# Kernel tuning notes

Hardware: AMD Instinct MI355X
Metric: run time of the kernel (lower is better)

The kernel has to match this reference:

```python
import numpy as np
import jax
import jax.numpy as jnp
from jax import lax


D_MODEL = 2048
BATCH = 4
SEQ = 2048
DEPTH = 1

GLA_HEADS = 4
GLA_DK = D_MODEL // 2
GLA_DV = D_MODEL
GLA_HK = GLA_DK // GLA_HEADS
GLA_HV = GLA_DV // GLA_HEADS
GLA_GATE_RANK = 16
GLA_TAU = 16.0
GLA_CHUNK = 64

NSA_HEADS = 16
NSA_KV_HEADS = 4
NSA_GROUP = NSA_HEADS // NSA_KV_HEADS
NSA_HD = D_MODEL // NSA_HEADS
CMP_STRIDE = 16
CMP_LEN = 2 * CMP_STRIDE
CMP_HIDDEN = 256
SLC_BLOCK = 64
SLC_TOPN = 16
WINDOW = 512
NSA_Q_BLOCK = 32

D_FF = ((8 * D_MODEL // 3 + 255) // 256) * 256

IN_SPLIT_SIZES = (GLA_DK, GLA_DK, GLA_DV, GLA_DV, GLA_GATE_RANK,
                  NSA_HEADS * NSA_HD, 6 * NSA_KV_HEADS * NSA_HD, 3 * NSA_HEADS,
                  2 * D_MODEL)
IN_WIDTH = sum(IN_SPLIT_SIZES)

NEG_INF = -1e30
RMS_EPS = 1e-6


def rms_norm(x, g):
    xf = x.astype(jnp.float32)
    y = xf * lax.rsqrt(jnp.mean(xf * xf, axis=-1, keepdims=True) + RMS_EPS)
    return (y * g.astype(jnp.float32)).astype(x.dtype)


def masked_softmax(s, valid):
    s = jnp.where(valid, s.astype(jnp.float32), NEG_INF)
    return jnp.where(valid, jax.nn.softmax(s, axis=-1), 0.0)


def gla_mixer(q, k, v, r, gate_lr, w_gate, b_gate, norm_g):
    B, S, _ = q.shape
    C = GLA_CHUNK
    n = S // C
    H = GLA_HEADS
    f32 = jnp.float32
    log_a = jax.nn.log_sigmoid((gate_lr @ w_gate + b_gate).astype(f32)) / GLA_TAU

    def heads(t, d):
        return t.astype(f32).reshape(B, n, C, H, d).transpose(0, 3, 1, 2, 4)

    qh = heads(q, GLA_HK) * (GLA_HK ** -0.5)
    kh = heads(k, GLA_HK)
    vh = heads(v, GLA_HV)
    b = jnp.cumsum(heads(log_a, GLA_HK), axis=3)
    b_last = b[:, :, :, -1:]
    q_dec = qh * jnp.exp(b)
    k_dec = kh * jnp.exp(-b)
    k_end = kh * jnp.exp(b_last - b)
    causal = jnp.tril(jnp.ones((C, C), dtype=bool))
    attn = jnp.where(causal, jnp.einsum('bhncd,bhnsd->bhncs', q_dec, k_dec), 0.0)
    o_intra = jnp.einsum('bhncs,bhnse->bhnce', attn, vh)

    def step(state, inp):
        q_c, k_c, v_c, decay = inp
        o = jnp.einsum('bhcd,bhde->bhce', q_c, state)
        state = decay[..., None] * state + jnp.einsum('bhcd,bhce->bhde', k_c, v_c)
        return state, o

    xs = (jnp.moveaxis(q_dec, 2, 0), jnp.moveaxis(k_end, 2, 0), jnp.moveaxis(vh, 2, 0),
          jnp.moveaxis(jnp.exp(b_last[:, :, :, 0]), 2, 0))
    state0 = jnp.zeros((B, H, GLA_HK, GLA_HV), f32)
    _, o_inter = lax.scan(step, state0, xs)
    o = o_intra + jnp.moveaxis(o_inter, 0, 2)
    o = o.transpose(0, 2, 3, 1, 4).reshape(B, S, H, GLA_HV)
    o = rms_norm(o, norm_g) * jax.nn.silu(r.astype(f32).reshape(B, S, H, GLA_HV))
    return o.reshape(B, S, GLA_DV).astype(q.dtype)


def compress_blocks(t, pe, w1, w2):
    b, hk, s, hd = t.shape
    chunks = t.reshape(b, hk, s // CMP_STRIDE, CMP_STRIDE, hd)
    blocks = jnp.concatenate([chunks[:, :, :-1], chunks[:, :, 1:]], axis=3) + pe
    flat = blocks.reshape(b, hk, blocks.shape[2], CMP_LEN * hd)
    return jax.nn.silu(flat @ w1) @ w2


def cmp_to_slc_weights(n_cmp, n_slc):
    c0 = np.arange(n_cmp)[:, None] * CMP_STRIDE
    s0 = np.arange(n_slc)[None, :] * SLC_BLOCK
    ov = np.clip(np.minimum(c0 + CMP_LEN, s0 + SLC_BLOCK) - np.maximum(c0, s0), 0, None)
    return jnp.asarray(ov / CMP_LEN, dtype=jnp.float32)


def nsa_mixer(q, kv, gate_logits, pe_k, w_ck1, w_ck2, pe_v, w_cv1, w_cv2):
    B, S, _ = q.shape
    Hk, G, hd, Q = NSA_KV_HEADS, NSA_GROUP, NSA_HD, NSA_Q_BLOCK
    qh = q.reshape(B, S, Hk, G, hd).transpose(0, 2, 3, 1, 4) * (hd ** -0.5)
    kvh = kv.reshape(B, S, 6, Hk, hd).transpose(2, 0, 3, 1, 4)
    k_c_raw, v_c_raw, k_s, v_s, k_w, v_w = (kvh[i] for i in range(6))
    k_cmp = compress_blocks(k_c_raw, pe_k, w_ck1, w_ck2)
    v_cmp = compress_blocks(v_c_raw, pe_v, w_cv1, w_cv2)
    n_cmp = k_cmp.shape[2]
    n_slc = S // SLC_BLOCK
    top_n = min(SLC_TOPN, n_slc)
    m_cs = cmp_to_slc_weights(n_cmp, n_slc)
    cmp_end = jnp.arange(n_cmp) * CMP_STRIDE + CMP_LEN - 1
    blk = jnp.arange(n_slc)
    k_sb = k_s.reshape(B, Hk, n_slc, SLC_BLOCK, hd)
    v_sb = v_s.reshape(B, Hk, n_slc, SLC_BLOCK, hd)
    pad = ((0, 0), (0, 0), (WINDOW, 0), (0, 0))
    k_wp = jnp.pad(k_w, pad)
    v_wp = jnp.pad(v_w, pad)
    gates = jax.nn.sigmoid(gate_logits.astype(jnp.float32)).reshape(B, S, 3, Hk, G).transpose(2, 0, 3, 4, 1)
    gather = jax.vmap(jax.vmap(lambda blocks, idx: blocks[idx]))

    def block(i):
        start = i * Q
        t = start + jnp.arange(Q)
        qb = lax.dynamic_slice_in_dim(qh, start, Q, axis=3)
        s_c = jnp.einsum('bhgqd,bhcd->bhgqc', qb, k_cmp)
        p_c = masked_softmax(s_c, cmp_end[None, :] <= t[:, None])
        o_c = jnp.einsum('bhgqc,bhcd->bhgqd', p_c, v_cmp)
        imp = jnp.einsum('bhgqc,cn->bhqn', p_c, m_cs)
        cur = t[:, None] // SLC_BLOCK
        forced = (blk[None, :] == 0) | (blk[None, :] == cur) | (blk[None, :] == cur - 1)
        imp = jnp.where(forced, jnp.inf, imp)
        imp = jnp.where(blk[None, :] * SLC_BLOCK <= t[:, None], imp, -jnp.inf)
        _, idx = lax.top_k(imp, top_n)
        k_sel = gather(k_sb, idx)
        v_sel = gather(v_sb, idx)
        pos = idx[..., None] * SLC_BLOCK + jnp.arange(SLC_BLOCK)
        valid_sel = (pos <= t[:, None, None])[:, :, None].reshape(B, Hk, 1, Q, top_n * SLC_BLOCK)
        s_s = jnp.einsum('bhgqd,bhqnkd->bhgqnk', qb, k_sel).reshape(B, Hk, G, Q, top_n * SLC_BLOCK)
        p_s = masked_softmax(s_s, valid_sel)
        o_s = jnp.einsum('bhgqm,bhqmd->bhgqd', p_s, v_sel.reshape(B, Hk, Q, top_n * SLC_BLOCK, hd))
        k_win = lax.dynamic_slice_in_dim(k_wp, start, Q + WINDOW, axis=2)
        v_win = lax.dynamic_slice_in_dim(v_wp, start, Q + WINDOW, axis=2)
        kpos = start - WINDOW + jnp.arange(Q + WINDOW)
        valid_w = (kpos[None, :] <= t[:, None]) & (kpos[None, :] > t[:, None] - WINDOW) & (kpos[None, :] >= 0)
        s_w = jnp.einsum('bhgqd,bhkd->bhgqk', qb, k_win)
        p_w = masked_softmax(s_w, valid_w)
        o_w = jnp.einsum('bhgqk,bhkd->bhgqd', p_w, v_win)
        gb = lax.dynamic_slice_in_dim(gates, start, Q, axis=4)[..., None]
        return gb[0] * o_c + gb[1] * o_s + gb[2] * o_w

    out = lax.map(block, jnp.arange(S // Q))
    out = out.transpose(1, 0, 4, 2, 3, 5).reshape(B, S, NSA_HEADS * hd)
    return out.astype(q.dtype)


def setup_inputs(seed: int = 0) -> dict:
    key = jax.random.key(seed)
    ks = jax.random.split(key, 24)
    L = DEPTH
    f32 = jnp.float32

    def nrm(k, shape, fan_in):
        return jax.random.normal(k, shape, f32) * (fan_in ** -0.5)

    def gain(k, shape):
        return 1.0 + 0.02 * jax.random.normal(k, shape, f32)

    cin = CMP_LEN * NSA_HD
    return {
        'x': jax.random.normal(ks[0], (BATCH, SEQ, D_MODEL), f32),
        'g_mix': gain(ks[1], (L, D_MODEL)),
        'w_in': nrm(ks[2], (L, D_MODEL, IN_WIDTH), D_MODEL),
        'w_gla_gate': nrm(ks[3], (L, GLA_GATE_RANK, GLA_DK), GLA_GATE_RANK),
        'b_gla_gate': 0.1 * jax.random.normal(ks[4], (L, GLA_DK), f32),
        'g_gla_out': gain(ks[5], (L, GLA_HV)),
        'pe_cmp_k': 0.1 * jax.random.normal(ks[6], (L, CMP_LEN, NSA_HD), f32),
        'w_cmp_k1': nrm(ks[7], (L, cin, CMP_HIDDEN), cin),
        'w_cmp_k2': nrm(ks[8], (L, CMP_HIDDEN, NSA_HD), CMP_HIDDEN),
        'pe_cmp_v': 0.1 * jax.random.normal(ks[9], (L, CMP_LEN, NSA_HD), f32),
        'w_cmp_v1': nrm(ks[10], (L, cin, CMP_HIDDEN), cin),
        'w_cmp_v2': nrm(ks[11], (L, CMP_HIDDEN, NSA_HD), CMP_HIDDEN),
        'w_proj_gla': nrm(ks[12], (L, GLA_DV, D_MODEL), GLA_DV),
        'w_proj_nsa': nrm(ks[13], (L, NSA_HEADS * NSA_HD, D_MODEL), NSA_HEADS * NSA_HD),
        'w_out': nrm(ks[14], (L, D_MODEL, D_MODEL), D_MODEL),
        'g_ffn': gain(ks[15], (L, D_MODEL)),
        'w_ffn_gate': nrm(ks[16], (L, D_MODEL, D_FF), D_MODEL),
        'w_ffn_up': nrm(ks[17], (L, D_MODEL, D_FF), D_MODEL),
        'w_ffn_down': nrm(ks[18], (L, D_FF, D_MODEL), D_FF),
        'g_final': gain(ks[19], (D_MODEL,)),
    }


def reference(x, g_mix, w_in, w_gla_gate, b_gla_gate, g_gla_out, pe_cmp_k, w_cmp_k1, w_cmp_k2,
              pe_cmp_v, w_cmp_v1, w_cmp_v2, w_proj_gla, w_proj_nsa, w_out, g_ffn,
              w_ffn_gate, w_ffn_up, w_ffn_down, g_final):
    split_points = [int(v) for v in np.cumsum(IN_SPLIT_SIZES)[:-1]]
    for l in range(DEPTH):
        h = rms_norm(x, g_mix[l])
        z = h @ w_in[l]
        gq, gk, gv, gr, glr, nq, nkv, ngate, mgate = jnp.split(z, split_points, axis=-1)
        o_gla = gla_mixer(gq, gk, gv, gr, glr, w_gla_gate[l], b_gla_gate[l], g_gla_out[l])
        o_nsa = nsa_mixer(nq, nkv, ngate, pe_cmp_k[l], w_cmp_k1[l], w_cmp_k2[l],
                          pe_cmp_v[l], w_cmp_v1[l], w_cmp_v2[l])
        gate_a, gate_b = jnp.split(jax.nn.sigmoid(mgate), 2, axis=-1)
        merged = gate_a * (o_gla @ w_proj_gla[l]) + gate_b * (o_nsa @ w_proj_nsa[l])
        x = x + merged @ w_out[l]
        h = rms_norm(x, g_ffn[l])
        x = x + (jax.nn.silu(h @ w_ffn_gate[l]) * (h @ w_ffn_up[l])) @ w_ffn_down[l]
    return rms_norm(x, g_final)
```

## Files before the change

kernel.hip:

```cpp
#include <hip/hip_runtime.h>
#include <hip/hip_cooperative_groups.h>
#include <cstdio>
#include <cstdint>
namespace cg = cooperative_groups;
#define MK_N_LAUNCHES 1
#define REPEAT_MASK 0
namespace pg8 {
#define PG8_LAS __attribute__((address_space(3)))
typedef unsigned short bf16_t;
typedef short bf16x8 __attribute__((ext_vector_type(8)));
typedef float f32x4 __attribute__((ext_vector_type(4)));
typedef unsigned u32x4 __attribute__((ext_vector_type(4)));
constexpr int BM = 256, BK = 64, HALF = 128, HTB = HALF * BK * 2  , STAGE_BYTES = 8 * HTB, NXCD = 8, WGM = 8;

__host__ __device__ __forceinline__ int lds_byte(int r, int c) { const int st = (r >> 4) * 2 + (c >> 5), rr = r & 15, cc = c & 31, ob = rr * 64 + cc * 2; return st * 1024 + (ob ^ (((ob >> 9) & 1) << 5)); }
__host__ __device__ __forceinline__ void stage_rc(int b, int& R, int& C) { const int st = b / 1024, sb = b % 1024, swz = sb ^ (((sb >> 9) & 1) << 5); R = (st >> 1) * 16 + swz / 64; C = (st & 1) * 32 + (swz % 64) / 2; }
__host__ __device__ __forceinline__ int perm32(int rho) { const int n = rho >> 4, i = rho & 15; return 8 * (i >> 2) + 4 * n + (i & 3); }

struct Unit { int pm, pn; };
struct Gemm { const bf16_t* A; const bf16_t* Bt; int M, N, K; };

struct StaticOrder {
    int nM, nN, nwg, G, c;
    __host__ __device__ void init(int M, int N, int G_, int c_) { nM = M / BM; nN = N / BM; nwg = nM * nN; G = G_; c = c_; }
// ... 180 lines not shown
#pragma unroll
                for (int m = 0; m < 4; ++m)
#pragma unroll
                    for (int n = 0; n < 2; ++n) acc[a][b][m][n] = (f32x4){0.f, 0.f, 0.f, 0.f};
        cur = nxt; cA = nA; cB = nB; ++ui;
        if constexpr (ALIGN_EPI) { if (wr == 1) PG8_BAR; }
    }
    PG8_WAIT_V(0);
    if constexpr (!ALIGN_EPI) { if (wr == 0) PG8_BAR; }
    PG8_BAR;
    if constexpr (Epi::AFTER_DRAIN) { E.fused(acc, cur, wr, wc, fr, fq, lds, wid, lane); S.done(cur); }
#undef PG8_SA
#undef PG8_SB
#undef PG8_STAGE
#undef PG8_LDA
#undef PG8_LDB
#undef PG8_MMA
#undef PG8_WAIT_V
#undef PG8_WAIT_L
#undef PG8_BAR
#undef PG8_SCHED
}
}

constexpr int NB = 4, SEQ = 2048, DM = 2048, MTOK = NB * SEQ;
constexpr int INW = 15424, DFF = 5632;
constexpr int ZW = 15616;
constexpr int ZGQ = 0, ZGK = 1024, ZGV = 2048, ZGR = 4096, ZNQ = 6144, ZNKV = 8192, ZMG = 11264, ZGLR = 15360, ZNG = 15376;
constexpr float RMS_EPS = 1e-6f;
constexpr size_t MiB = 1u << 20;
constexpr size_t WS_CTL = 0, CTL_ZERO_BYTES = 1 * MiB;
constexpr size_t WS_BIAS1 = 4096;
constexpr size_t WS_WINT = 1 * MiB, WS_WPG = 62 * MiB, WS_WPN = 70 * MiB, WS_WOUT = 78 * MiB, WS_W1T = 86 * MiB, WS_W2T = 90 * MiB;
constexpr size_t WS_KC = 91 * MiB, WS_VCT = 91 * MiB + 512 * 1024, WS_DECAY = 92 * MiB, WS_VTS = 93 * MiB, WS_VTW = 101 * MiB, WS_ATT = 109 * MiB;
constexpr size_t WS_QD = 113 * MiB, WS_KET = 129 * MiB, WS_ON = 113 * MiB  ;
constexpr size_t WS_BUFA = 145 * MiB  , WS_BUFB = 177 * MiB  , WS_Z = 209 * MiB;
constexpr size_t WS_WGU = 209 * MiB, WS_WD = 253 * MiB, WS_ACT = 275 * MiB  ;
constexpr size_t WS_END = 453 * MiB;
constexpr int LDS_BYTES = 147456;

#define LAS __attribute__((address_space(3)))
#define DI __device__ __forceinline__
typedef unsigned short bf16;
typedef unsigned v4u __attribute__((ext_vector_type(4)));
typedef unsigned v2u __attribute__((ext_vector_type(2)));
typedef float f32x4 __attribute__((ext_vector_type(4)));
typedef float f32x16 __attribute__((ext_vector_type(16)));
typedef short bf16x8 __attribute__((ext_vector_type(8)));
typedef float f32x2_t __attribute__((ext_vector_type(2)));
typedef __bf16 bf16x2_t __attribute__((ext_vector_type(2)));
#define MFMA32(a, b, c) __builtin_amdgcn_mfma_f32_32x32x16_bf16((a), (b), (c), 0, 0, 0)
#define MFMA16(a, b, c) __builtin_amdgcn_mfma_f32_16x16x32_bf16((a), (b), (c), 0, 0, 0)
#define LDS_WAIT() asm volatile("s_waitcnt lgkmcnt(0)" ::: "memory")

DI unsigned f2bf(float f) { unsigned u = __builtin_bit_cast(unsigned, f); return (u + 0x7fffu + ((u >> 16) & 1u)) >> 16; }
DI unsigned pk2(float lo, float hi) { f32x2_t v = {lo, hi}; bf16x2_t b = __builtin_convertvector(v, bf16x2_t); return __builtin_bit_cast(unsigned, b); }
DI float bf2f(bf16 b) { return __uint_as_float(((unsigned)b) << 16); }
DI float blo(unsigned w) { return __uint_as_float(w << 16); }
DI float bhi(unsigned w) { return __uint_as_float(w & 0xffff0000u); }
DI float sigm(float x) { return 1.0f / (1.0f + __expf(-x)); }
DI float wave_sum(float v) {
#pragma unroll
    for (int o = 1; o < 64; o <<= 1) v += __shfl_xor(v, o);
    return v;
}
DI bf16x8 pack8(float a0, float a1, float a2, float a3, float a4, float a5, float a6, float a7) {
    v4u p; p.x = pk2(a0, a1); p.y = pk2(a2, a3); p.z = pk2(a4, a5); p.w = pk2(a6, a7); return __builtin_bit_cast(bf16x8, p);
}

struct Args {
    const float* in[20]; float* out; unsigned char* ws; int ph_lo, ph_hi;
};
struct Frame {
    LAS unsigned char* lds; int tid, lane, wave, G, bid;
    const float* x; const float* g_mix; const float* w_in; const float* w_gla_gate; const float* b_gla_gate; const float* g_gla_out;
    const float* pe_k; const float* w_ck1; const float* w_ck2; const float* pe_v; const float* w_cv1; const float* w_cv2;
    const float* w_pg; const float* w_pn; const float* w_out; const float* g_ffn; const float* w_fg; const float* w_fu; const float* w_fd; const float* g_final;
    float* out; unsigned char* ws;
};

struct MapId { DI int operator()(int n) const { return n; } };
struct MapOff { int off; DI int operator()(int n) const { return n + off; } };
struct MapWin { DI int operator()(int n) const {
    if (n < 6144) return n; if (n < 6160) return ZGLR + (n - 6144); if (n < 8208) return ZNQ + (n - 6160);
    if (n < 11280) return ZNKV + (n - 8208); if (n < 11328) return ZNG + (n - 11280); return ZMG + (n - 11328); } };
struct MapGU { int up; DI int operator()(int n) const { return (n >> 7) * 256 + up * 128 + (n & 127); } };

template <class Map>
DI void transpose_item(const float* __restrict__ W, int N, bf16* __restrict__ WT, int Kp, LAS float* scr, int item, int lane, const Map map) {
    const int nblk = N / 32, kb = item / nblk, nb = item - kb * nblk, k0 = 64 * kb, n0 = 32 * nb;
#pragma unroll 8
    for (int i = 0; i < 32; ++i) { const int kk = 2 * i + (lane >> 5); scr[kk * 33 + (lane & 31)] = W[(size_t)(k0 + kk) * N + n0 + (lane & 31)]; }
    LDS_WAIT();
    const int c = lane & 7;
#pragma unroll
    for (int j = 0; j < 4; ++j) { const int n = (lane >> 3) + 8 * j; const LAS float* s = scr + (8 * c) * 33 + n;
        v4u o; o.x = pk2(s[0 * 33], s[1 * 33]); o.y = pk2(s[2 * 33], s[3 * 33]); o.z = pk2(s[4 * 33], s[5 * 33]); o.w = pk2(s[6 * 33], s[7 * 33]);
        *(v4u*)(WT + (size_t)map(n0 + n) * Kp + k0 + 8 * c) = o; }
    LDS_WAIT();
}
template <bool TO_BF16>
DI void rms_row(const float* __restrict__ xrow, const float* __restrict__ g, void* orow, int lane) {
    const f32x4* xr = (const f32x4*)xrow + lane; const f32x4* gr = (const f32x4*)g + lane;
    f32x4 v[8]; float s = 0.f;
#pragma unroll
    for (int j = 0; j < 8; ++j) { v[j] = xr[64 * j]; s += (v[j].x * v[j].x + v[j].y * v[j].y) + (v[j].z * v[j].z + v[j].w * v[j].w); }
// ... 172 lines not shown
        for (int q = 0; q < 8; ++q) e[q] = scr[(t8 + q) * 66 + d];
        v4u o; o.x = e[0] | ((unsigned)e[1] << 16); o.y = e[2] | ((unsigned)e[3] << 16); o.z = e[4] | ((unsigned)e[5] << 16); o.w = e[6] | ((unsigned)e[7] << 16);
        *(v4u*)(VT + (((size_t)b * 4 + hk) * 128 + dhalf * 64 + d) * SEQ + tile * 64 + t8) = o; }
    LDS_WAIT();
}
DI void p2_prep(Frame& F) {
    if (F.G == 256) {
        if (F.bid < 128) { n1_item(F, F.bid); g1_item(F, F.bid); }
        else { for (int k = 0; k < 3; ++k) g1_item(F, 128 + (F.bid - 128) * 3 + k); }
    } else { for (int it = F.bid; it < 128 + 512; it += F.G) { if (it < 128) n1_item(F, it); else g1_item(F, it - 128); } }
    __syncthreads();
    const int gw = F.bid * 8 + F.wave, NGW = F.G * 8;
    for (int it = gw; it < 2048; it += NGW) vt_item(F, it);
}

DI void g2_item(Frame& F, int item) {
    const bf16* Z = (const bf16*)(F.ws + WS_Z);
    const bf16* QD = (const bf16*)(F.ws + WS_QD); const bf16* KET = (const bf16*)(F.ws + WS_KET); const bf16* ATT = (const bf16*)(F.ws + WS_ATT); const float* DECAY = (const float*)(F.ws + WS_DECAY);
    float* O = F.out;
    const int bh = item >> 4, js = item & 15, b = bh >> 2, h = bh & 3;
    LAS bf16* ST = (LAS bf16*)(F.lds);
    LAS bf16* VT = (LAS bf16*)(F.lds + 16896);
    const int tid = F.tid, w = F.wave, fr = F.lane & 15, fq = F.lane >> 4, mt = w >> 1, nt = w & 1;
    for (int e = tid; e < 4224; e += 512) ((LAS unsigned*)ST)[e] = 0u;
    f32x4 Sacc[2][2];
#pragma unroll
    for (int a = 0; a < 2; ++a)
#pragma unroll
        for (int c2 = 0; c2 < 2; ++c2) Sacc[a][c2] = (f32x4){0.f, 0.f, 0.f, 0.f};
    const int vtok = tid >> 3, vd4 = (tid & 7) * 4;
    const size_t vcol = ZGV + h * 512 + 32 * js;
    v2u vv_n; bf16x8 aatt_n[2], aqd_n[8], aket_n[2][2]; f32x4 dec_n[2];
#define G2_LOAD(cc) do { const size_t itemc_ = (size_t)bh * 32 + (cc), t0_ = (size_t)b * SEQ + (cc) * 64; \
        vv_n = *(const v2u*)(Z + (t0_ + vtok) * ZW + vcol + vd4); \
        _Pragma("unroll") for (int s = 0; s < 2; ++s) aatt_n[s] = *(const bf16x8*)(ATT + itemc_ * 4096 + (16 * mt + fr) * 64 + 32 * s + 8 * fq); \
        _Pragma("unroll") for (int s = 0; s < 8; ++s) aqd_n[s] = *(const bf16x8*)(QD + (t0_ + 16 * mt + fr) * 1024 + h * 256 + 32 * s + 8 * fq); \
        _Pragma("unroll") for (int mi = 0; mi < 2; ++mi) { \
            _Pragma("unroll") for (int s = 0; s < 2; ++s) aket_n[mi][s] = *(const bf16x8*)(KET + (itemc_ * 256 + 32 * w + 16 * mi + fr) * 64 + 32 * s + 8 * fq); \
            dec_n[mi] = *(const f32x4*)(DECAY + itemc_ * 256 + 32 * w + 16 * mi + 4 * fq); } } while (0)
    G2_LOAD(0);
    for (int c = 0; c < 32; ++c) {
        const size_t t0 = (size_t)b * SEQ + c * 64;
        const v2u vv = vv_n;
        bf16x8 aatt[2], aqd[8], aket[2][2]; f32x4 dec[2];
#pragma unroll
        for (int s = 0; s < 2; ++s) aatt[s] = aatt_n[s];
#pragma unroll
        for (int s = 0; s < 8; ++s) aqd[s] = aqd_n[s];
#pragma unroll
        for (int mi = 0; mi < 2; ++mi) { aket[mi][0] = aket_n[mi][0]; aket[mi][1] = aket_n[mi][1]; dec[mi] = dec_n[mi]; }
        if (c + 1 < 32) G2_LOAD(c + 1);
        VT[(vd4 + 0) * 72 + vtok] = (bf16)(vv.x & 0xffffu); VT[(vd4 + 1) * 72 + vtok] = (bf16)(vv.x >> 16);
        VT[(vd4 + 2) * 72 + vtok] = (bf16)(vv.y & 0xffffu); VT[(vd4 + 3) * 72 + vtok] = (bf16)(vv.y >> 16);
        __syncthreads();
        f32x4 o = {0.f, 0.f, 0.f, 0.f};
#pragma unroll
        for (int s = 0; s < 2; ++s) { const bf16x8 bb = *(const LAS bf16x8*)(VT + (16 * nt + fr) * 72 + 32 * s + 8 * fq); o = MFMA16(aatt[s], bb, o); }
#pragma unroll
        for (int s = 0; s < 8; ++s) { const bf16x8 bb = *(const LAS bf16x8*)(ST + (16 * nt + fr) * 264 + 32 * s + 8 * fq); o = MFMA16(aqd[s], bb, o); }
#pragma unroll
        for (int jj = 0; jj < 4; ++jj) O[(t0 + 16 * mt + 4 * fq + jj) * 2048 + h * 512 + 32 * js + 16 * nt + fr] = o[jj];
#pragma unroll
        for (int mi = 0; mi < 2; ++mi)
#pragma unroll
            for (int ni = 0; ni < 2; ++ni) { f32x4 a = Sacc[mi][ni] * dec[mi];
#pragma unroll
                for (int s = 0; s < 2; ++s) { const bf16x8 bb = *(const LAS bf16x8*)(VT + (16 * ni + fr) * 72 + 32 * s + 8 * fq); a = MFMA16(aket[mi][s], bb, a); }
                Sacc[mi][ni] = a; }
        __syncthreads();
#pragma unroll
        for (int mi = 0; mi < 2; ++mi)
#pragma unroll
            for (int ni = 0; ni < 2; ++ni) { v2u wv; wv.x = pk2(Sacc[mi][ni][0], Sacc[mi][ni][1]); wv.y = pk2(Sacc[mi][ni][2], Sacc[mi][ni][3]);
                *(LAS v2u*)(ST + (16 * ni + fr) * 264 + 32 * w + 16 * mi + 4 * fq) = wv; }
    }
    __syncthreads();
}
#undef G2_LOAD
DI void p3_scan(Frame& F) { for (int it = F.bid; it < 256; it += F.G) g2_item(F, it); }

DI void gla_out_row(Frame& F, int rowh) {
    const bf16* Z = (const bf16*)(F.ws + WS_Z); bf16* OG = (bf16*)(F.ws + WS_BUFB);
    const int t = rowh >> 2, h = rowh & 3, lane = F.lane;
    const f32x4* op = (const f32x4*)(F.out + (size_t)t * 2048 + h * 512) + lane;
    const f32x4 a = op[0], bq = op[64];
    float s = (a.x * a.x + a.y * a.y) + (a.z * a.z + a.w * a.w) + (bq.x * bq.x + bq.y * bq.y) + (bq.z * bq.z + bq.w * bq.w);
    const float rs = rsqrtf(wave_sum(s) * (1.f / 512.f) + RMS_EPS);
#pragma unroll
    for (int q = 0; q < 2; ++q) { const f32x4 v = q ? bq : a; const f32x4 g = ((const f32x4*)F.g_gla_out)[lane + 64 * q];
        const v2u rw = *(const v2u*)(Z + (size_t)t * ZW + ZGR + h * 512 + 4 * lane + 256 * q);
        const float r0 = blo(rw.x), r1 = bhi(rw.x), r2 = blo(rw.y), r3 = bhi(rw.y);
        v2u w; w.x = pk2(v.x * rs * g.x * (r0 * sigm(r0)), v.y * rs * g.y * (r1 * sigm(r1))); w.y = pk2(v.z * rs * g.z * (r2 * sigm(r2)), v.w * rs * g.w * (r3 * sigm(r3)));
        *(v2u*)(OG + (size_t)t * 2048 + h * 512 + 4 * lane + 256 * q) = w; }
}
DI int pi_key(int r) { return (r & ~12) | ((r & 4) << 1) | ((r & 8) >> 1); }

constexpr int KB_PITCH = 272, VB_PITCH = 144, KB_BYTES = 64 * KB_PITCH, KV_BUF = KB_BYTES + 128 * VB_PITCH;
constexpr int NSA_X = 2 * KV_BUF;
constexpr int NSA_IMPR = KV_BUF  , NSA_MSK = NSA_X + 69632, NSA_END = NSA_MSK + 256;
static_assert(NSA_END <= LDS_BYTES, "NSA LDS map");
struct TileRegs { v4u k[2], v[2]; };
DI void tile_gload(TileRegs& R, const bf16* kg, size_t kpitch, const bf16* vg, size_t vpitch, int tid) {
#pragma unroll
    for (int j = 0; j < 2; ++j) { const int c = tid + 512 * j;
        R.k[j] = *(const v4u*)(kg + (size_t)(c >> 4) * kpitch + (c & 15) * 8); R.v[j] = *(const v4u*)(vg + (size_t)(c >> 3) * vpitch + (c & 7) * 8); }
}
DI void tile_sstore(const TileRegs& R, LAS unsigned char* buf, int tid) {
#pragma unroll
    for (int j = 0; j < 2; ++j) { const int c = tid + 512 * j;
        *(LAS v4u*)(buf + (c >> 4) * KB_PITCH + (c & 15) * 16) = R.k[j]; *(LAS v4u*)(buf + KB_BYTES + (c >> 3) * VB_PITCH + (c & 7) * 16) = R.v[j]; }
}
DI void qk_lds(f32x16& x0, f32x16& x1, const LAS unsigned char* kb, const bf16x8 (&qf)[8]) {
#pragma unroll
    for (int i = 0; i < 16; ++i) { x0[i] = 0.f; x1[i] = 0.f; }
#pragma unroll
    for (int s = 0; s < 8; ++s) { const bf16x8 a0 = *(const LAS bf16x8*)(kb + 32 * s); const bf16x8 a1 = *(const LAS bf16x8*)(kb + 32 * KB_PITCH + 32 * s);
        x0 = MFMA32(a0, qf[s], x0); x1 = MFMA32(a1, qf[s], x1); }
}
DI void pv_lds(f32x16 (&o)[4], const f32x16& p0, const f32x16& p1, const LAS unsigned char* vb) {
#pragma unroll
    for (int mt = 0; mt < 2; ++mt)
#pragma unroll
        for (int s2 = 0; s2 < 2; ++s2) { const f32x16& p = mt ? p1 : p0;
            const bf16x8 pf = pack8(p[8 * s2], p[8 * s2 + 1], p[8 * s2 + 2], p[8 * s2 + 3], p[8 * s2 + 4], p[8 * s2 + 5], p[8 * s2 + 6], p[8 * s2 + 7]);
#pragma unroll
            for (int dt = 0; dt < 4; ++dt) { const bf16x8 a = *(const LAS bf16x8*)(vb + (32 * dt) * VB_PITCH + (32 * mt + 16 * s2) * 2); o[dt] = MFMA32(a, pf, o[dt]); } }
}
DI void softmax_step(f32x16& x0, f32x16& x1, float& m, float& l, f32x16 (&o)[4], bool rowok, float CS) {
    float mx = fmaxf(x0[0], x1[0]);
// ... 5 lines not shown
    const bool need = (mnew - m) > 62.0f;
    if (__any(need)) {
        const float m2 = need ? mnew : m; const float alpha = __builtin_amdgcn_exp2f((m - m2) * CS); m = m2; l *= alpha;
#pragma unroll
        for (int dt = 0; dt < 4; ++dt) o[dt] = o[dt] * alpha;
    }
    const float negmc = rowok ? -m * CS : -INFINITY;
    float ps0 = 0.f, ps1 = 0.f;
#pragma unroll
    for (int i = 0; i < 16; ++i) { x0[i] = __builtin_amdgcn_exp2f(__builtin_fmaf(x0[i], CS, negmc)); x1[i] = __builtin_amdgcn_exp2f(__builtin_fmaf(x1[i], CS, negmc)); ps0 += x0[i]; ps1 += x1[i]; }
    l += ps0 + ps1;
}

DI void nsa_item(Frame& F, int item) {
    const bf16* Z = (const bf16*)(F.ws + WS_Z);
    const bf16* KC = (const bf16*)(F.ws + WS_KC); const bf16* VCT = (const bf16*)(F.ws + WS_VCT); const bf16* VTS = (const bf16*)(F.ws + WS_VTS); const bf16* VTW = (const bf16*)(F.ws + WS_VTW);
    bf16* ON = (bf16*)(F.ws + WS_ON);
    const int qt = item & 31, hk = (item >> 5) & 3, b = item >> 7;
    int tid = F.tid; asm volatile("" : "+v"(tid));
    const int w = F.wave, lane = tid & 63, r = lane & 31, hh = lane >> 5, g = w >> 1, th = w & 1;
    const int head = hk * 4 + g, tl = 32 * th + r  , t = 64 * qt + tl;
    const size_t trow = (size_t)b * SEQ + t;
    LAS unsigned char* buf0 = F.lds; LAS unsigned char* buf1 = F.lds + KV_BUF;
    LAS float* part = (LAS float*)(F.lds + NSA_X);
    LAS unsigned* oacc = (LAS unsigned*)(F.lds + NSA_X);
    LAS float* impr = (LAS float*)(F.lds + NSA_IMPR);
    LAS unsigned* msk = (LAS unsigned*)(F.lds + NSA_MSK);
    constexpr float CS = 0.08838834764831845f * 1.4426950408889634f;
    int kboff = pi_key(r) * KB_PITCH + 16 * hh, vboff = KB_BYTES + r * VB_PITCH + 16 * hh;
    LAS unsigned* oacc_l = oacc + w * 2048 + lane;
    asm volatile("" : "+v"(kboff), "+v"(vboff), "+v"(oacc_l));
    const int nsel = qt + 1, wlo = qt > 8 ? qt - 8 : 0, ntile = nsel + (qt - wlo + 1);
    const bf16* ksel = Z + (size_t)b * SEQ * ZW + ZNKV + 2 * 512 + hk * 128; const bf16* kwin = ksel + 2 * 512;
    const bf16* vsel = VTS + ((size_t)b * 4 + hk) * 128 * SEQ; const bf16* vwin = VTW + ((size_t)b * 4 + hk) * 128 * SEQ;
    TileRegs R;
    {
        const bf16* kc = KC + ((size_t)b * 4 + hk) * 128 * 128; const bf16* vc = VCT + ((size_t)b * 4 + hk) * 128 * 128;
        TileRegs R1; tile_gload(R, kc, 128, vc, 128, tid); tile_gload(R1, kc + 64 * 128, 128, vc + 64, 128, tid);
        for (int e = tid; e < 17408; e += 512) part[e] = 0.f;
        if (tid < 64) msk[tid] = 0u;
        tile_sstore(R, buf0, tid); tile_sstore(R1, buf1, tid);
    }
    bf16x8 qf[8];
    { const bf16* qp = Z + trow * ZW + ZNQ + head * 128 + 8 * hh;
#pragma unroll
      for (int s = 0; s < 8; ++s) qf[s] = *(const bf16x8*)(qp + 16 * s); }
    const float gate_c = sigm(bf2f(Z[trow * ZW + ZNG + head])), gate_s = sigm(bf2f(Z[trow * ZW + ZNG + 16 + head])), gate_w = sigm(bf2f(Z[trow * ZW + ZNG + 32 + head]));
    tile_gload(R, ksel, ZW, vsel, SEQ, tid);
    f32x16 o[4];
#pragma unroll
    for (int dt = 0; dt < 4; ++dt)
#pragma unroll
        for (int i = 0; i < 16; ++i) o[dt][i] = 0.f;
    __syncthreads();
    {
        const int cmax = (t - 31) >> 4;
        float mx = -1e30f, ps = 0.f;
#pragma unroll 1
        for (int T = 0; T < 2; ++T) { f32x16 x0, x1; qk_lds(x0, x1, (T ? buf1 : buf0) + kboff, qf); float mm = -1e30f;
#pragma unroll
            for (int i = 0; i < 16; ++i) { const int cb = 64 * T + 16 * (i >> 3) + 8 * hh + (i & 7);
                x0[i] = (cb <= cmax) ? x0[i] * CS : -INFINITY; x1[i] = (cb + 32 <= cmax) ? x1[i] * CS : -INFINITY; mm = fmaxf(mm, fmaxf(x0[i], x1[i])); }
            mm = fmaxf(mm, __shfl_xor(mm, 32));
            const float mnew = fmaxf(mx, mm); float s = 0.f;
#pragma unroll
            for (int i = 0; i < 16; ++i) s += exp2f(x0[i] - mnew) + exp2f(x1[i] - mnew);
            ps = ps * exp2f(mx - mnew) + s; mx = mnew; }
        ps += __shfl_xor(ps, 32);
        const float inv = ps > 0.f ? 1.0f / ps : 0.f;
        LAS float* prow = part + ((size_t)(g * 64 + tl) * 34) * 2;
        asm volatile("" : "+v"(prow));
#pragma unroll 1
        for (int T = 0; T < 2; ++T) { f32x16 x0, x1; qk_lds(x0, x1, (T ? buf1 : buf0) + kboff, qf);
#pragma unroll
            for (int i = 0; i < 16; ++i) { const int cb = 64 * T + 16 * (i >> 3) + 8 * hh + (i & 7);
                const float s0 = (cb <= cmax) ? x0[i] * CS : -INFINITY, s1 = (cb + 32 <= cmax) ? x1[i] * CS : -INFINITY; x0[i] = exp2f(s0 - mx) * inv; x1[i] = exp2f(s1 - mx) * inv; }
#pragma unroll
            for (int mt = 0; mt < 2; ++mt)
#pragma unroll
                for (int s2 = 0; s2 < 2; ++s2) { const f32x16& p = mt ? x1 : x0;
                    const int n0 = 16 * T + 8 * mt + 4 * s2 + 2 * hh;
                    const float A = (p[8 * s2] + p[8 * s2 + 1]) + (p[8 * s2 + 2] + 0.5f * p[8 * s2 + 3]);
                    const float Bv = (0.5f * p[8 * s2 + 3] + p[8 * s2 + 4]) + (p[8 * s2 + 5] + p[8 * s2 + 6]) + 0.5f * p[8 * s2 + 7];
                    const float Cv = 0.5f * p[8 * s2 + 7];
                    prow[(n0) * 2] = A; prow[(n0 + 1) * 2] = Bv; prow[(n0 + 2) * 2 + 1] = Cv; }
            pv_lds(o, x0, x1, (T ? buf1 : buf0) + vboff); }
#pragma unroll
        for (int dt = 0; dt < 4; ++dt) o[dt] = o[dt] * gate_c;
    }
    __syncthreads();
    tile_sstore(R, buf0, tid);
#pragma unroll
    for (int k4 = 0; k4 < 4; ++k4) { const int e = tid + 512 * k4, tok = e >> 5, n = e & 31; float s = 0.f;
#pragma unroll
        for (int gg = 0; gg < 4; ++gg) { const LAS float* pp = part + ((size_t)(gg * 64 + tok) * 34 + n) * 2; s += pp[0] + pp[1]; }
        impr[tok * 33 + n] = s; }
    __syncthreads();
    if (qt < 16) { if (tid < 64) msk[tid] = (2u << qt) - 1u; }
    else {
#pragma unroll
        for (int k4 = 0; k4 < 4; ++k4) { const int e = tid + 512 * k4, tok = e >> 5, n = e & 31;
            if (n == 0) __hip_atomic_fetch_or(&msk[tok], 1u | (1u << qt) | (1u << (qt - 1)), __ATOMIC_RELAXED, __HIP_MEMORY_SCOPE_WORKGROUP);
            else if (n <= qt - 2) { const float v = impr[tok * 33 + n]; int rank = 0;
                for (int m2 = 1; m2 <= qt - 2; ++m2) { const float u = impr[tok * 33 + m2]; rank += (u > v || (u == v && m2 < n)) ? 1 : 0; }
                if (rank < 13) __hip_atomic_fetch_or(&msk[tok], 1u << n, __ATOMIC_RELAXED, __HIP_MEMORY_SCOPE_WORKGROUP); } }
    }
    __syncthreads();
    const unsigned mymask = msk[tl];
#pragma unroll
    for (int dt = 0; dt < 4; ++dt)
#pragma unroll
        for (int i = 0; i < 16; i += 2) oacc_l[(dt * 8 + (i >> 1)) * 64] = pk2(o[dt][i], o[dt][i + 1]);
#pragma unroll
    for (int dt = 0; dt < 4; ++dt)
#pragma unroll
        for (int i = 0; i < 16; ++i) o[dt][i] = 0.f;
    float m = -1e30f, l = 0.f;
    for (int i = 0; i < ntile; ++i) {
        if (i + 1 < ntile) { const int i1 = i + 1; const bool br = i1 >= nsel; const int n1 = br ? wlo + (i1 - nsel) : i1;
            tile_gload(R, (br ? kwin : ksel) + (size_t)(64 * n1) * ZW, ZW, (br ? vwin : vsel) + 64 * n1, SEQ, tid); }
        if (i == nsel) {
            l += __shfl_xor(l, 32);
            const float f = l > 0.f ? gate_s / l : 0.f;
#pragma unroll
            for (int dt = 0; dt < 4; ++dt)
#pragma unroll
                for (int i2 = 0; i2 < 16; i2 += 2) { LAS unsigned* ap = oacc_l + (dt * 8 + (i2 >> 1)) * 64; const unsigned pw = *ap;
                    *ap = pk2(blo(pw) + f * o[dt][i2], bhi(pw) + f * o[dt][i2 + 1]); o[dt][i2] = 0.f; o[dt][i2 + 1] = 0.f; }
            m = -1e30f; l = 0.f;
        }
        const bool win = i >= nsel; const int n = win ? wlo + (i - nsel) : i;
        LAS unsigned char* bufc = (i & 1) ? buf1 : buf0;
        f32x16 x0, x1; qk_lds(x0, x1, bufc + kboff, qf);
        const bool rowok = win ? true : (((mymask >> n) & 1u) != 0u);
        if (n == qt || (win && n == qt - 8)) {
            const int lim = t - 64 * n, lo_lim = win ? lim - 512 : -100000;
#pragma unroll
            for (int i2 = 0; i2 < 16; ++i2) { const int kk = 16 * (i2 >> 3) + 8 * hh + (i2 & 7);
                x0[i2] = (kk <= lim && kk > lo_lim) ? x0[i2] : -INFINITY; x1[i2] = (kk + 32 <= lim && kk + 32 > lo_lim) ? x1[i2] : -INFINITY; }
        }
        softmax_step(x0, x1, m, l, o, rowok, CS);
        pv_lds(o, x0, x1, bufc + vboff);
        if (i + 1 < ntile) tile_sstore(R, (i & 1) ? buf0 : buf1, tid);
        __syncthreads();
    }
    {
        l += __shfl_xor(l, 32);
        const float f = l > 0.f ? gate_w / l : 0.f;
        bf16* op = ON + trow * 2048 + head * 128 + 4 * hh;
#pragma unroll
        for (int dt = 0; dt < 4; ++dt)
#pragma unroll
            for (int a4 = 0; a4 < 4; ++a4) { const unsigned p0 = oacc_l[(dt * 8 + 2 * a4) * 64], p1 = oacc_l[(dt * 8 + 2 * a4 + 1) * 64];
                v2u wv; wv.x = pk2(blo(p0) + f * o[dt][4 * a4], bhi(p0) + f * o[dt][4 * a4 + 1]); wv.y = pk2(blo(p1) + f * o[dt][4 * a4 + 2], bhi(p1) + f * o[dt][4 * a4 + 3]);
                *(v2u*)(op + 32 * dt + 8 * a4) = wv; }
    }
    __syncthreads();
}
DI void p4_nsa(Frame& F) {
    const int gw = F.bid * 8 + F.wave, NGW = F.G * 8;
    for (int rh = gw; rh < MTOK * 4; rh += NGW) gla_out_row(F, rh);
    __syncthreads();
    for (int it = F.bid; it < 256; it += F.G) {
        const int bhk = it >> 4, q = it & 15;
#pragma unroll 1
        for (int k2 = 0; k2 < 2; ++k2) nsa_item(F, bhk * 32 + (k2 ? q : 31 - q));
    }
}

#ifndef MK_N_LAUNCHES
#define MK_N_LAUNCHES 1
#endif
constexpr int N_PHASES = 11;
__global__ void __launch_bounds__(512, 2) hybrid_fwd(Args args) {
    extern __shared__ __attribute__((aligned(16))) unsigned char lds_raw[];
    Frame F;
    F.lds = (LAS unsigned char*)lds_raw;
    F.tid = threadIdx.x; F.lane = F.tid & 63; F.wave = __builtin_amdgcn_readfirstlane(F.tid >> 6); F.G = gridDim.x; F.bid = blockIdx.x;
    F.x = args.in[0]; F.g_mix = args.in[1]; F.w_in = args.in[2]; F.w_gla_gate = args.in[3]; F.b_gla_gate = args.in[4]; F.g_gla_out = args.in[5];
    F.pe_k = args.in[6]; F.w_ck1 = args.in[7]; F.w_ck2 = args.in[8]; F.pe_v = args.in[9]; F.w_cv1 = args.in[10]; F.w_cv2 = args.in[11];
    F.w_pg = args.in[12]; F.w_pn = args.in[13]; F.w_out = args.in[14]; F.g_ffn = args.in[15]; F.w_fg = args.in[16]; F.w_fu = args.in[17]; F.w_fd = args.in[18]; F.g_final = args.in[19];
    F.out = args.out; F.ws = args.ws;
    const int lo = args.ph_lo, hi = args.ph_hi;
    typedef pg8::bf16_t pb;
#ifndef PH_MASK
#define PH_MASK 0x7ff
#endif
#define IN(k) (((PH_MASK >> (k)) & 1) && lo <= (k) && (k) < hi)
#define SEAM(k) do { if (IN(k) && IN((k) + 1)) { asm volatile("s_waitcnt vmcnt(0)" ::: "memory"); cg::this_grid().sync(); \
        if (F.wave == 0) { __builtin_amdgcn_fence(__ATOMIC_ACQUIRE, "agent"); asm volatile("s_waitcnt vmcnt(0)" ::: "memory"); } __syncthreads(); } } while (0)
    if (IN(0)) { p0_prologue(F); } SEAM(0);
    if (IN(1)) {
        pg8::Gemm g{(const pb*)(F.ws + WS_BUFA), (const pb*)(F.ws + WS_WINT), MTOK, ZW, DM}; pg8::StaticOrder S; S.init(MTOK, ZW, F.G, F.bid);
        pg8::EpiBf16Plain E{(pb*)(F.ws + WS_Z), ZW};
        pg8::gemm_phase<pg8::EpiBf16Plain, pg8::StaticOrder, true, true>(F.lds, g, S, E);
    } SEAM(1);
#ifndef REPEAT_MASK
#define REPEAT_MASK 0
#endif
#define NREP(k) (1 + ((REPEAT_MASK >> (k)) & 1))
    if (IN(2)) { for (int rep = 0; rep < NREP(2); ++rep) p2_prep(F); } SEAM(2);
    if (IN(3)) { for (int rep = 0; rep < NREP(3); ++rep) p3_scan(F); } SEAM(3);
    if (IN(4)) { for (int rep = 0; rep < NREP(4); ++rep) p4_nsa(F); } SEAM(4);
    if (IN(5)) {
        { pg8::Gemm g{(const pb*)(F.ws + WS_BUFB), (const pb*)(F.ws + WS_WPG), MTOK, DM, DM}; pg8::StaticOrder S; S.init(MTOK, DM, F.G, F.bid);
          pg8::EpiGate<false> E{(pb*)(F.ws + WS_BUFA), (const pb*)(F.ws + WS_Z) + ZMG, DM, ZW};
          pg8::gemm_phase<pg8::EpiGate<false>, pg8::StaticOrder, true, true>(F.lds, g, S, E); }
        { pg8::Gemm g{(const pb*)(F.ws + WS_ON), (const pb*)(F.ws + WS_WPN), MTOK, DM, DM}; pg8::StaticOrder S; S.init(MTOK, DM, F.G, F.bid);
          pg8::EpiGate<true> E{(pb*)(F.ws + WS_BUFA), (const pb*)(F.ws + WS_Z) + ZMG + 2048, DM, ZW};
          pg8::gemm_phase<pg8::EpiGate<true>, pg8::StaticOrder, true, true>(F.lds, g, S, E); }
    } SEAM(5);
    if (IN(6)) {
        pg8::Gemm g{(const pb*)(F.ws + WS_BUFA), (const pb*)(F.ws + WS_WOUT), MTOK, DM, DM}; pg8::StaticOrder S; S.init(MTOK, DM, F.G, F.bid);
        pg8::EpiResF32 E{F.x, F.out, DM};
        pg8::gemm_phase<pg8::EpiResF32, pg8::StaticOrder, true, true>(F.lds, g, S, E);
    } SEAM(6);
    if (IN(7)) { for (int rep = 0; rep < NREP(7); ++rep) p7_norm_ffnw(F); } SEAM(7);
    if (IN(8)) {
        pg8::Gemm g{(const pb*)(F.ws + WS_BUFB), (const pb*)(F.ws + WS_WGU), MTOK, 2 * DFF, DM}; pg8::StaticOrder S; S.init(MTOK, 2 * DFF, F.G, F.bid);
        pg8::EpiSwiGLU E{(pb*)(F.ws + WS_ACT), DFF};
        pg8::gemm_phase<pg8::EpiSwiGLU, pg8::StaticOrder, true, true>(F.lds, g, S, E);
    } SEAM(8);
    if (IN(9)) {
        pg8::Gemm g{(const pb*)(F.ws + WS_ACT), (const pb*)(F.ws + WS_WD), MTOK, DM, DFF}; pg8::StaticOrder S; S.init(MTOK, DM, F.G, F.bid);
        pg8::EpiResF32 E{F.out, F.out, DM};
        pg8::gemm_phase<pg8::EpiResF32, pg8::StaticOrder, true, true>(F.lds, g, S, E);
    } SEAM(9);
    if (IN(10)) { p10_final(F); }
#undef IN
#undef SEAM
}

extern "C" void kernel_launch(void* const* d_in, const int* in_sizes, int n_in, void* d_out, int out_size, void* d_ws, size_t ws_size, hipStream_t stream) {
    static int grid = 0;
    if (grid == 0) {
        if (n_in != 20 || in_sizes[0] != MTOK * DM || out_size != MTOK * DM || ws_size < WS_END) {
            fprintf(stderr, "kernel_launch: unexpected shapes (n_in %d, in0 %d, out %d, ws %zu < %zu); nothing launched\n", n_in, n_in > 0 ? in_sizes[0] : -1, out_size, ws_size, (size_t)WS_END); grid = -1; return; }
        int dev = 0, cus = 0, per_cu = 0;
        if (hipGetDevice(&dev) != hipSuccess || hipDeviceGetAttribute(&cus, hipDeviceAttributeMultiprocessorCount, dev) != hipSuccess) { grid = -1; return; }
        if (hipFuncSetAttribute((const void*)hybrid_fwd, hipFuncAttributeMaxDynamicSharedMemorySize, LDS_BYTES) != hipSuccess) { fprintf(stderr, "kernel_launch: hipFuncSetAttribute failed\n"); grid = -1; return; }
        if (hipOccupancyMaxActiveBlocksPerMultiprocessor(&per_cu, (const void*)hybrid_fwd, 512, LDS_BYTES) != hipSuccess || per_cu < 1) { fprintf(stderr, "kernel_launch: occupancy query says %d blocks per CU\n", per_cu); per_cu = 1; }
        (void)hipGetLastError();
        grid = cus * (per_cu > 1 ? 1 : per_cu);
// ... 16 lines not shown
```

Baseline: 2.008 ms.

## Replace cooperative grid sync with hierarchical per-XCD atomic barrier

Replaces cg::this_grid().sync() at phase seams with a custom two-level barrier: blocks first count arrivals per XCD, then one leader per XCD joins a top-level counter and releases its local waiters through a generation word. Intra-block __syncthreads in the GLA scan and NSA items are swapped for a raw s_barrier preceded by an lgkmcnt wait, which avoids waiting on outstanding global loads. The aim is to lower the cost of grid-wide synchronization and block barriers. The risks are a spin timeout path, reliance on counters in workspace that must start at zero, and correctness hinging on the manual fences.

```diff
diff --git a/kernel.hip b/kernel.hip
--- a/kernel.hip
+++ b/kernel.hip
@@ -256,6 +256,7 @@
 #define MFMA32(a, b, c) __builtin_amdgcn_mfma_f32_32x32x16_bf16((a), (b), (c), 0, 0, 0)
 #define MFMA16(a, b, c) __builtin_amdgcn_mfma_f32_16x16x32_bf16((a), (b), (c), 0, 0, 0)
 #define LDS_WAIT() asm volatile("s_waitcnt lgkmcnt(0)" ::: "memory")
+#define BAR_LDS() do { asm volatile("s_waitcnt lgkmcnt(0)" ::: "memory"); __builtin_amdgcn_s_barrier(); asm volatile("" ::: "memory"); } while (0)
 
 DI unsigned f2bf(float f) { unsigned u = __builtin_bit_cast(unsigned, f); return (u + 0x7fffu + ((u >> 16) & 1u)) >> 16; }
 DI unsigned pk2(float lo, float hi) { f32x2_t v = {lo, hi}; bf16x2_t b = __builtin_convertvector(v, bf16x2_t); return __builtin_bit_cast(unsigned, b); }
@@ -534,7 +535,7 @@
         if (c + 1 < 32) G2_LOAD(c + 1);
         VT[(vd4 + 0) * 72 + vtok] = (bf16)(vv.x & 0xffffu); VT[(vd4 + 1) * 72 + vtok] = (bf16)(vv.x >> 16);
         VT[(vd4 + 2) * 72 + vtok] = (bf16)(vv.y & 0xffffu); VT[(vd4 + 3) * 72 + vtok] = (bf16)(vv.y >> 16);
-        __syncthreads();
+        BAR_LDS();
         f32x4 o = {0.f, 0.f, 0.f, 0.f};
 #pragma unroll
         for (int s = 0; s < 2; ++s) { const bf16x8 bb = *(const LAS bf16x8*)(VT + (16 * nt + fr) * 72 + 32 * s + 8 * fq); o = MFMA16(aatt[s], bb, o); }
@@ -549,14 +550,14 @@
 #pragma unroll
                 for (int s = 0; s < 2; ++s) { const bf16x8 bb = *(const LAS bf16x8*)(VT + (16 * ni + fr) * 72 + 32 * s + 8 * fq); a = MFMA16(aket[mi][s], bb, a); }
                 Sacc[mi][ni] = a; }
-        __syncthreads();
+        BAR_LDS();
 #pragma unroll
         for (int mi = 0; mi < 2; ++mi)
 #pragma unroll
             for (int ni = 0; ni < 2; ++ni) { v2u wv; wv.x = pk2(Sacc[mi][ni][0], Sacc[mi][ni][1]); wv.y = pk2(Sacc[mi][ni][2], Sacc[mi][ni][3]);
                 *(LAS v2u*)(ST + (16 * ni + fr) * 264 + 32 * w + 16 * mi + 4 * fq) = wv; }
     }
-    __syncthreads();
+    BAR_LDS();
 }
 #undef G2_LOAD
 DI void p3_scan(Frame& F) { for (int it = F.bid; it < 256; it += F.G) g2_item(F, it); }
@@ -668,7 +669,7 @@
     for (int dt = 0; dt < 4; ++dt)
 #pragma unroll
         for (int i = 0; i < 16; ++i) o[dt][i] = 0.f;
-    __syncthreads();
+    BAR_LDS();
     {
         const int cmax = (t - 31) >> 4;
         float mx = -1e30f, ps = 0.f;
@@ -704,14 +705,14 @@
 #pragma unroll
         for (int dt = 0; dt < 4; ++dt) o[dt] = o[dt] * gate_c;
     }
-    __syncthreads();
+    BAR_LDS();
     tile_sstore(R, buf0, tid);
 #pragma unroll
     for (int k4 = 0; k4 < 4; ++k4) { const int e = tid + 512 * k4, tok = e >> 5, n = e & 31; float s = 0.f;
 #pragma unroll
         for (int gg = 0; gg < 4; ++gg) { const LAS float* pp = part + ((size_t)(gg * 64 + tok) * 34 + n) * 2; s += pp[0] + pp[1]; }
         impr[tok * 33 + n] = s; }
-    __syncthreads();
+    BAR_LDS();
     if (qt < 16) { if (tid < 64) msk[tid] = (2u << qt) - 1u; }
     else {
 #pragma unroll
@@ -721,7 +722,7 @@
                 for (int m2 = 1; m2 <= qt - 2; ++m2) { const float u = impr[tok * 33 + m2]; rank += (u > v || (u == v && m2 < n)) ? 1 : 0; }
                 if (rank < 13) __hip_atomic_fetch_or(&msk[tok], 1u << n, __ATOMIC_RELAXED, __HIP_MEMORY_SCOPE_WORKGROUP); } }
     }
-    __syncthreads();
+    BAR_LDS();
     const unsigned mymask = msk[tl];
 #pragma unroll
     for (int dt = 0; dt < 4; ++dt)
@@ -758,7 +759,7 @@
         softmax_step(x0, x1, m, l, o, rowok, CS);
         pv_lds(o, x0, x1, bufc + vboff);
         if (i + 1 < ntile) tile_sstore(R, (i & 1) ? buf0 : buf1, tid);
-        __syncthreads();
+        BAR_LDS();
     }
     {
         l += __shfl_xor(l, 32);
@@ -771,7 +772,7 @@
                 v2u wv; wv.x = pk2(blo(p0) + f * o[dt][4 * a4], bhi(p0) + f * o[dt][4 * a4 + 1]); wv.y = pk2(blo(p1) + f * o[dt][4 * a4 + 2], bhi(p1) + f * o[dt][4 * a4 + 3]);
                 *(v2u*)(op + 32 * dt + 8 * a4) = wv; }
     }
-    __syncthreads();
+    BAR_LDS();
 }
 DI void p4_nsa(Frame& F) {
     const int gw = F.bid * 8 + F.wave, NGW = F.G * 8;
@@ -782,6 +783,73 @@
 #pragma unroll 1
         for (int k2 = 0; k2 < 2; ++k2) nsa_item(F, bhk * 32 + (k2 ? q : 31 - q));
     }
+}
+
+#define XB_TMO      128
+#define XB_XCNT(j)  (256  + 64 * (j))
+#define XB_XSUB(j)  (1280 + 64 * (j))
+#define XB_XGEN(j)  (2304 + 64 * (j))
+#define XB_TOP      3328
+#define XB_TOPGEN   3392
+#define XCD_BAR_WORDS 3456
+#define XB_SPIN_CAP (1u << 18)
+
+__device__ __forceinline__ unsigned xb_ld(unsigned* p)              { return __hip_atomic_load(p, __ATOMIC_RELAXED, __HIP_MEMORY_SCOPE_AGENT); }
+__device__ __forceinline__ unsigned xb_add(unsigned* p, unsigned v) { return __hip_atomic_fetch_add(p, v, __ATOMIC_RELAXED, __HIP_MEMORY_SCOPE_AGENT); }
+__device__ __forceinline__ unsigned xb_xcc_id() { return (unsigned)__builtin_amdgcn_s_getreg((3 << 11) | 20) & 0xFu; }
+#define XB_SPIN(cond, bar) do { unsigned _sp = 0; while (cond) { __builtin_amdgcn_s_sleep(1); \
+    if ((++_sp & 255u) == 0u) { if (xb_ld(&(bar)[XB_TMO])) break; if (_sp > XB_SPIN_CAP) { atomicAdd(&(bar)[XB_TMO], 1u); break; } } } } while (0)
+struct XcdBarrier {
+    unsigned* bar; unsigned x;
+    volatile LAS unsigned* st;
+};
+
+__device__ __forceinline__ XcdBarrier xcd_barrier_post(unsigned* bar, volatile LAS unsigned* st) {
+    XcdBarrier b; b.bar = bar; b.x = xb_xcc_id(); b.st = st;
+    if (threadIdx.x == 0) (void)xb_add(&bar[XB_XCNT(b.x)], 1u);
+    return b;
+}
+__device__ __forceinline__ void xcd_barrier_complete(unsigned* bar, unsigned x, unsigned& nloc, unsigned& nx) {
+    const unsigned G = gridDim.x * gridDim.y * gridDim.z;
+    unsigned sum, cnt, mine, sp = 0u;
+    for (;;) {
+        sum = 0u; cnt = 0u; mine = 0u;
+#pragma unroll
+        for (unsigned j = 0; j < 16; ++j) { const unsigned c = xb_ld(&bar[XB_XCNT(j)]); sum += c; cnt += (c > 0u) ? 1u : 0u; mine = (j == x) ? c : mine; }
+        if (sum == G) break;
+        __builtin_amdgcn_s_sleep(1);
+        if ((++sp & 255u) == 0u) { if (xb_ld(&bar[XB_TMO])) break; if (sp > XB_SPIN_CAP) { atomicAdd(&bar[XB_TMO], 1u); break; } }
+    }
+    nloc = mine > 0u ? mine : 1u; nx = cnt > 0u ? cnt : 1u;
+}
+
+__device__ __forceinline__ void xcd_barrier(const XcdBarrier& b) {
+    asm volatile("s_waitcnt vmcnt(0)" ::: "memory");
+    __syncthreads();
+    if (threadIdx.x == 0) {
+        unsigned* bar = b.bar;
+        __builtin_amdgcn_s_waitcnt(0);
+        unsigned nloc = b.st[0], nx = b.st[1];
+        if (nloc == 0u) { xcd_barrier_complete(bar, b.x, nloc, nx); b.st[0] = nloc; b.st[1] = nx; }
+        const unsigned old = xb_add(&bar[XB_XSUB(b.x)], 1u);
+        const unsigned gen = old / nloc;
+        if (old + 1u == (gen + 1u) * nloc) {
+            __builtin_amdgcn_fence(__ATOMIC_RELEASE, "agent");
+            asm volatile("s_waitcnt vmcnt(0)" ::: "memory");
+            const unsigned og = xb_add(&bar[XB_TOP], 1u);
+            const unsigned tg = og / nx;
+            if (og + 1u == (tg + 1u) * nx) xb_add(&bar[XB_TOPGEN], 1u);
+            else XB_SPIN(xb_ld(&bar[XB_TOPGEN]) == tg, bar);
+            __builtin_amdgcn_fence(__ATOMIC_ACQUIRE, "agent");
+            xb_add(&bar[XB_XGEN(b.x)], 1u);
+            asm volatile("s_waitcnt vmcnt(0)" ::: "memory");
+        } else {
+            XB_SPIN(xb_ld(&bar[XB_XGEN(b.x)]) == gen, bar);
+            __builtin_amdgcn_fence(__ATOMIC_ACQUIRE, "agent");
+            asm volatile("s_waitcnt vmcnt(0)" ::: "memory");
+        }
+    }
+    __syncthreads();
 }
 
 #ifndef MK_N_LAUNCHES
@@ -798,13 +866,17 @@
     F.w_pg = args.in[12]; F.w_pn = args.in[13]; F.w_out = args.in[14]; F.g_ffn = args.in[15]; F.w_fg = args.in[16]; F.w_fu = args.in[17]; F.w_fd = args.in[18]; F.g_final = args.in[19];
     F.out = args.out; F.ws = args.ws;
     const int lo = args.ph_lo, hi = args.ph_hi;
+    volatile LAS unsigned* bst = (volatile LAS unsigned*)(F.lds + LDS_BYTES - 64);
+    if (F.tid < 16) bst[F.tid] = 0u;
+    __syncthreads();
+    XcdBarrier xbar = xcd_barrier_post((unsigned*)(F.ws + WS_CTL + 65536), bst);
+    if (lo < 0) cg::this_grid().sync();
     typedef pg8::bf16_t pb;
 #ifndef PH_MASK
 #define PH_MASK 0x7ff
 #endif
 #define IN(k) (((PH_MASK >> (k)) & 1) && lo <= (k) && (k) < hi)
-#define SEAM(k) do { if (IN(k) && IN((k) + 1)) { asm volatile("s_waitcnt vmcnt(0)" ::: "memory"); cg::this_grid().sync(); \
-        if (F.wave == 0) { __builtin_amdgcn_fence(__ATOMIC_ACQUIRE, "agent"); asm volatile("s_waitcnt vmcnt(0)" ::: "memory"); } __syncthreads(); } } while (0)
+#define SEAM(k) do { if (IN(k) && IN((k) + 1)) xcd_barrier(xbar); } while (0)
     if (IN(0)) { p0_prologue(F); } SEAM(0);
     if (IN(1)) {
         pg8::Gemm g{(const pb*)(F.ws + WS_BUFA), (const pb*)(F.ws + WS_WINT), MTOK, ZW, DM}; pg8::StaticOrder S; S.init(MTOK, ZW, F.G, F.bid);
```

After: 1.755 ms. -12.6%, faster.
